# Kernel optimization log

Hardware: AMD Instinct MI355X
Metric: run time of the kernel (lower is better)

The kernel has to match this reference:

```python
"""Hybrid decoder trunk: DEPTH layers with parallel head groups (Hymba-style) that mix
three token mixers in every layer, followed by a gated conv-MLP channel mixer, all with
sandwich RMSNorm.

Per layer:
  h   = RMSNorm_pre(x)
  p   = h @ w_in  (one combined projection; columns split among head groups)
  pool group  (4 channel groups x 64): causal trailing mean over 2/4/8/16 positions minus token,
              per-group 64x64 linear map, per-channel scale
  conv group  (4 heads x 64): B * causal_dwconv3(C * u)
  attn group  (8 query heads / 2 kv heads x 64): sliding-window (128) GQA, NoPE, learned
              per-head attention sinks, banded 128-blocks
  x   = x + RMSNorm_post(concat(pool, conv, attn) @ w_o)
  x   = x + RMSNorm_post(W_down(silu(g) * v)),  [g, v] = causal_dwconv3(RMSNorm_pre(x) @ W_up) + b

Inputs: x (BATCH, SEQ, D_MODEL) float32 and per-layer parameters stacked on a leading DEPTH axis.
Output: (BATCH, SEQ, D_MODEL).
"""
import jax, jax.numpy as jnp
from jax import lax

D_MODEL = 1024
BATCH = 8
SEQ = 4096
DEPTH = 4

MIX_WIDTH = D_MODEL
POOL_WINDOWS = (2, 4, 8, 16)
N_POOL_GROUPS = 4
POOL_WIDTH = D_MODEL // 4
POOL_GROUP = POOL_WIDTH // N_POOL_GROUPS
CONV_WIDTH = D_MODEL // 4
CONV_K = 3
HEAD_DIM = 64
N_Q_HEADS = (D_MODEL // 2) // HEAD_DIM
N_KV_HEADS = 2
GQA_GROUP = N_Q_HEADS // N_KV_HEADS
Q_WIDTH = N_Q_HEADS * HEAD_DIM
KV_WIDTH = N_KV_HEADS * HEAD_DIM
WINDOW = 128
BLOCK = 128
IN_SIZES = (POOL_WIDTH, CONV_WIDTH, CONV_WIDTH, CONV_WIDTH, Q_WIDTH, KV_WIDTH, KV_WIDTH)
IN_WIDTH = POOL_WIDTH + 3 * CONV_WIDTH + Q_WIDTH + 2 * KV_WIDTH
D_FF = 2816
EPS = 1e-6
NEG_INF = -1e30


def rms_norm(x, g):
    xf = x.astype(jnp.float32)
    y = xf * lax.rsqrt(jnp.mean(xf * xf, axis=-1, keepdims=True) + EPS)
    return (y * g.astype(jnp.float32)).astype(x.dtype)


def causal_dwconv(u, w):
    k = w.shape[0]
    s = u.shape[1]
    up = jnp.pad(u, ((0, 0), (k - 1, 0), (0, 0)))
    y = up[:, 0:s, :] * w[0]
    for j in range(1, k):
        y = y + up[:, j:j + s, :] * w[j]
    return y


def pool_mixer(u, w_grp, scale):
    bn, s, _ = u.shape
    uf = u.astype(jnp.float32)
    cs = jnp.pad(jnp.cumsum(uf, axis=1), ((0, 0), (1, 0), (0, 0)))
    cnt_base = jnp.arange(1, s + 1, dtype=jnp.int32)
    outs = []
    for g, w in enumerate(POOL_WINDOWS):
        c = cs[:, :, g * POOL_GROUP:(g + 1) * POOL_GROUP]
        lagged = jnp.pad(c, ((0, 0), (w - 1, 0), (0, 0)))[:, :s, :]
        cnt = jnp.minimum(cnt_base, w).astype(jnp.float32)
        mean = (c[:, 1:, :] - lagged) / cnt[None, :, None]
        outs.append(mean - uf[:, :, g * POOL_GROUP:(g + 1) * POOL_GROUP])
    d = jnp.stack(outs, axis=2)
    y = jnp.einsum('bsgc,gcd->bsgd', d, w_grp.astype(jnp.float32)).reshape(bn, s, POOL_WIDTH)
    return (y * scale.astype(jnp.float32)).astype(u.dtype)


def swa_sink_attention(q, k, v, sinks):
    bn, s, _ = q.shape
    nb = s // BLOCK
    qb = q.reshape(bn, nb, BLOCK, N_KV_HEADS, GQA_GROUP, HEAD_DIM)
    kb = k.reshape(bn, nb, BLOCK, N_KV_HEADS, HEAD_DIM)
    vb = v.reshape(bn, nb, BLOCK, N_KV_HEADS, HEAD_DIM)
    pad = ((0, 0), (1, 0), (0, 0), (0, 0), (0, 0))
    kk = jnp.concatenate([jnp.pad(kb, pad)[:, :nb], kb], axis=2)
    vv = jnp.concatenate([jnp.pad(vb, pad)[:, :nb], vb], axis=2)
    scores = jnp.einsum('bnqhgd,bnkhd->bnhgqk', qb, kk,
                        preferred_element_type=jnp.float32) * (HEAD_DIM ** -0.5)
    blk = jnp.arange(nb, dtype=jnp.int32)[:, None, None] * BLOCK
    qpos = blk + jnp.arange(BLOCK, dtype=jnp.int32)[None, :, None]
    kpos = blk - BLOCK + jnp.arange(2 * BLOCK, dtype=jnp.int32)[None, None, :]
    diff = qpos - kpos
    mask = (diff >= 0) & (diff < WINDOW) & (kpos >= 0)
    scores = jnp.where(mask[None, :, None, None, :, :], scores, NEG_INF)
    sink = jnp.broadcast_to(
        sinks.astype(jnp.float32).reshape(1, 1, N_KV_HEADS, GQA_GROUP, 1, 1),
        scores.shape[:-1] + (1,))
    probs = jax.nn.softmax(jnp.concatenate([scores, sink], axis=-1), axis=-1)[..., :2 * BLOCK]
    out = jnp.einsum('bnhgqk,bnkhd->bnqhgd', probs.astype(vv.dtype), vv)
    return out.reshape(bn, s, Q_WIDTH)


def setup_inputs(seed: int = 0) -> dict:
    key = jax.random.key(seed)
    ks = jax.random.split(key, 16)
    f32 = jnp.float32

    def nrm(k, shape, scale):
        return jax.random.normal(k, shape, f32) * scale

    def gain(k, width):
        return 1.0 + 0.1 * jax.random.normal(k, (DEPTH, width), f32)

    return {
        "x": nrm(ks[0], (BATCH, SEQ, D_MODEL), 1.0),
        "norm_mix_pre": gain(ks[1], D_MODEL),
        "w_in": nrm(ks[2], (DEPTH, D_MODEL, IN_WIDTH), D_MODEL ** -0.5),
        "pool_w": nrm(ks[3], (DEPTH, N_POOL_GROUPS, POOL_GROUP, POOL_GROUP), POOL_GROUP ** -0.5),
        "pool_scale": gain(ks[4], POOL_WIDTH),
        "conv_w": nrm(ks[5], (DEPTH, CONV_K, CONV_WIDTH), CONV_K ** -0.5),
        "attn_sinks": nrm(ks[6], (DEPTH, N_Q_HEADS), 0.5),
        "w_o": nrm(ks[7], (DEPTH, MIX_WIDTH, D_MODEL), MIX_WIDTH ** -0.5),
        "norm_mix_post": gain(ks[8], D_MODEL),
        "norm_ffn_pre": gain(ks[9], D_MODEL),
        "ffn_w_up": nrm(ks[10], (DEPTH, D_MODEL, 2 * D_FF), D_MODEL ** -0.5),
        "ffn_conv_w": nrm(ks[11], (DEPTH, CONV_K, 2 * D_FF), CONV_K ** -0.5),
        "ffn_conv_b": nrm(ks[12], (DEPTH, 2 * D_FF), 0.02),
        "ffn_w_down": nrm(ks[13], (DEPTH, D_FF, D_MODEL), D_FF ** -0.5),
        "norm_ffn_post": gain(ks[14], D_MODEL),
    }


def reference(x, norm_mix_pre, w_in, pool_w, pool_scale, conv_w, attn_sinks, w_o,
              norm_mix_post, norm_ffn_pre, ffn_w_up, ffn_conv_w, ffn_conv_b, ffn_w_down,
              norm_ffn_post):
    offsets = []
    acc = 0
    for sz in IN_SIZES[:-1]:
        acc += sz
        offsets.append(acc)
    for l in range(DEPTH):
        h = rms_norm(x, norm_mix_pre[l])
        proj = jnp.einsum('bsd,de->bse', h, w_in[l])
        u_pool, g_b, g_c, u_conv, q, k, v = jnp.split(proj, offsets, axis=-1)
        y_pool = pool_mixer(u_pool, pool_w[l], pool_scale[l])
        y_conv = g_b * causal_dwconv(g_c * u_conv, conv_w[l])
        y_attn = swa_sink_attention(q, k, v, attn_sinks[l])
        mix = jnp.einsum('bse,ed->bsd', jnp.concatenate([y_pool, y_conv, y_attn], axis=-1), w_o[l])
        x = x + rms_norm(mix, norm_mix_post[l])
        h = rms_norm(x, norm_ffn_pre[l])
        up = causal_dwconv(jnp.einsum('bsd,df->bsf', h, ffn_w_up[l]), ffn_conv_w[l]) + ffn_conv_b[l]
        gate, val = jnp.split(up, 2, axis=-1)
        ff = jnp.einsum('bsf,fd->bsd', jax.nn.silu(gate) * val, ffn_w_down[l])
        x = x + rms_norm(ff, norm_ffn_post[l])
    return x
```

## Files before the change

### kernel.hip

```cpp
#include <hip/hip_runtime.h>
#include <hip/hip_cooperative_groups.h>
#include <cstdio>
#include <cstdint>
namespace cg = cooperative_groups;
namespace pg8 {
#define PG8_LAS __attribute__((address_space(3)))
typedef unsigned short bf16_t;
typedef short bf16x8 __attribute__((ext_vector_type(8)));
typedef float f32x4 __attribute__((ext_vector_type(4)));
typedef unsigned u32x4 __attribute__((ext_vector_type(4)));
constexpr int BM = 256, BK = 64, HALF = 128, HTB = HALF * BK * 2  , STAGE_BYTES = 8 * HTB, NXCD = 8, WGM = 8;

__host__ __device__ __forceinline__ int lds_byte(int r, int c) { const int st = (r >> 4) * 2 + (c >> 5), rr = r & 15, cc = c & 31, ob = rr * 64 + cc * 2; return st * 1024 + (ob ^ (((ob >> 9) & 1) << 5)); }
__host__ __device__ __forceinline__ void stage_rc(int b, int& R, int& C) { const int st = b / 1024, sb = b % 1024, swz = sb ^ (((sb >> 9) & 1) << 5); R = (st >> 1) * 16 + swz / 64; C = (st & 1) * 32 + (swz % 64) / 2; }
__host__ __device__ __forceinline__ int perm32(int rho) { const int n = rho >> 4, i = rho & 15; return 8 * (i >> 2) + 4 * n + (i & 3); }

struct Unit { int pm, pn; };
struct Gemm { const bf16_t* A; const bf16_t* Bt; int M, N, K; };

struct StaticOrder {
    int nM, nN, nwg, G, c;
    __host__ __device__ void init(int M, int N, int G_, int c_) { nM = M / BM; nN = N / BM; nwg = nM * nN; G = G_; c = c_; }
    __host__ __device__ bool next(int i, Unit& u) const {
        const long L = (long)i * G + c; if (L >= nwg) return false;
// ... 172 lines not shown
            if (last && has_next) S.a_ready(nxt);
            if constexpr (SP2) {
            PG8_LDB(B0, 0, 0); PG8_LDB(B1, 0, 1); PG8_SCHED; PG8_LDA(At, 0, 0); PG8_STAGE(PG8_SA(1, 1), a1 + hstep, voffA);
            PG8_WAIT_V(8); PG8_WAIT_L(0); PG8_BAR; PG8_MMA(0, 0, At, B0); PG8_MMA(0, 1, At, B1); PG8_BAR; PG8_SCHED;
            PG8_LDA(At, 0, 1); PG8_STAGE(PG8_SB(0, 0), b2, voffB); PG8_STAGE(PG8_SB(0, 1), b2 + hstep, voffB); PG8_STAGE(PG8_SA(0, 0), a2, voffA);
            PG8_WAIT_V(8); PG8_WAIT_L(0); PG8_BAR; PG8_MMA(1, 0, At, B0); PG8_MMA(1, 1, At, B1); PG8_BAR; PG8_SCHED;
            PG8_LDB(B0, 1, 0); PG8_LDB(B1, 1, 1); PG8_SCHED; PG8_LDA(At, 1, 0); PG8_STAGE(PG8_SA(0, 1), a2 + hstep, voffA);
            PG8_WAIT_V(8); PG8_WAIT_L(0); PG8_BAR; PG8_MMA(0, 0, At, B0); PG8_MMA(0, 1, At, B1); PG8_BAR; PG8_SCHED;
            PG8_LDA(At, 1, 1); PG8_STAGE(PG8_SB(1, 0), b3, voffB); PG8_STAGE(PG8_SB(1, 1), b3 + hstep, voffB); PG8_STAGE(PG8_SA(1, 0), a3, voffA);
            PG8_WAIT_V(8); PG8_WAIT_L(0); PG8_BAR; PG8_MMA(1, 0, At, B0); PG8_MMA(1, 1, At, B1); PG8_BAR; PG8_SCHED;
            } else {
            PG8_LDB(B0, 0, 0); PG8_SCHED; PG8_LDA(At, 0, 0); PG8_STAGE(PG8_SA(1, 1), a1 + hstep, voffA);
            PG8_WAIT_L(8); PG8_BAR; PG8_WAIT_L(0); PG8_MMA(0, 0, At, B0); PG8_BAR; PG8_SCHED;
            PG8_LDB(B1, 0, 1); PG8_STAGE(PG8_SB(0, 0), b2, voffB);
            PG8_BAR; PG8_WAIT_L(0); PG8_MMA(0, 1, At, B1); PG8_BAR;
            PG8_LDA(At, 0, 1); PG8_STAGE(PG8_SA(0, 0), a2, voffA);
            PG8_BAR; PG8_WAIT_L(0); PG8_MMA(1, 0, At, B0); PG8_BAR; PG8_SCHED;
            PG8_STAGE(PG8_SB(0, 1), b2 + hstep, voffB);
            PG8_WAIT_V(6); PG8_BAR; PG8_MMA(1, 1, At, B1); PG8_BAR;
            PG8_LDB(B0, 1, 0); PG8_SCHED; PG8_LDA(At, 1, 0); PG8_STAGE(PG8_SA(0, 1), a2 + hstep, voffA);
            PG8_WAIT_L(8); PG8_BAR; PG8_WAIT_L(0); PG8_MMA(0, 0, At, B0); PG8_BAR; PG8_SCHED;
            PG8_LDB(B1, 1, 1); PG8_STAGE(PG8_SB(1, 0), b3, voffB);
            PG8_BAR; PG8_WAIT_L(0); PG8_MMA(0, 1, At, B1); PG8_BAR;
            PG8_LDA(At, 1, 1); PG8_STAGE(PG8_SA(1, 0), a3, voffA);
            PG8_BAR; PG8_WAIT_L(0); PG8_MMA(1, 0, At, B0); PG8_BAR; PG8_SCHED;
            PG8_STAGE(PG8_SB(1, 1), b3 + hstep, voffB);
            PG8_WAIT_V(6); PG8_BAR; PG8_MMA(1, 1, At, B1); PG8_BAR;
            }
        }
        if constexpr (ALIGN_EPI) { if (wr == 0) PG8_BAR; }
        if constexpr (!Epi::AFTER_DRAIN) { E(acc, cur, wr, wc, fr, fq); S.done(cur); }
        if (!has_next) break;
#pragma unroll
        for (int a = 0; a < 2; ++a)
#pragma unroll
            for (int b = 0; b < 2; ++b)
#pragma unroll
                for (int m = 0; m < 4; ++m)
#pragma unroll
                    for (int n = 0; n < 2; ++n) acc[a][b][m][n] = (f32x4){0.f, 0.f, 0.f, 0.f};
        cur = nxt; cA = nA; cB = nB; ++ui;
        if constexpr (ALIGN_EPI) { if (wr == 1) PG8_BAR; }
    }
    PG8_WAIT_V(0);
    if constexpr (!ALIGN_EPI) { if (wr == 0) PG8_BAR; }
    PG8_BAR;
    if constexpr (Epi::AFTER_DRAIN) { E.fused(acc, cur, wr, wc, fr, fq, lds, wid, lane); S.done(cur); }
#undef PG8_SA
#undef PG8_SB
#undef PG8_STAGE
#undef PG8_LDA
#undef PG8_LDB
#undef PG8_MMA
#undef PG8_WAIT_V
#undef PG8_WAIT_L
#undef PG8_BAR
#undef PG8_SCHED
}
}

constexpr int NWAVES = 8;
constexpr int BATCH = 8, SEQ = 4096, D = 1024, DEPTH = 4, M = BATCH * SEQ;
constexpr int INW = 1792, FF = 2816, UPW = 2 * FF;
constexpr int C_GB = 256, C_GC = 512, C_UC = 768, C_Q = 1024, C_K = 1536, C_V = 1664;
constexpr float EPS = 1e-6f;
constexpr float LOG2E = 1.4426950408889634f;

constexpr size_t MiB = 1u << 20;
constexpr size_t WS_CTL = 0, CTL_ZERO_BYTES = 64 * 1024;
constexpr size_t WS_W = 1 * MiB;
constexpr size_t W_LAYER = 22 * MiB, W_IN = 0, W_O = (size_t)INW * D * 2, W_UP = W_O + (size_t)D * D * 2, W_DN = W_UP + (size_t)UPW * D * 2;
static_assert(W_DN + (size_t)D * FF * 2 <= W_LAYER, "weight layer map");
constexpr size_t WS_POOLT = 89 * MiB;
constexpr size_t WS_XN = 90 * MiB;
constexpr size_t WS_PROJ = 154 * MiB;
constexpr size_t WS_MIX = 266 * MiB;
constexpr size_t WS_H = 154 * MiB;
constexpr size_t WS_Y = 330 * MiB;
constexpr size_t WS_HEAD = 394 * MiB, WS_TAIL = 400 * MiB;
constexpr size_t WS_RSTD = 406 * MiB;
constexpr size_t WS_END = 407 * MiB;
static_assert(WS_PROJ + (size_t)M * INW * 2 <= WS_MIX && WS_H + (size_t)M * FF * 2 <= WS_Y && WS_HEAD + (size_t)128 * 2 * UPW * 4 <= WS_TAIL, "d_ws map");

constexpr int RING_BYTES = 131072, BND_OFF = RING_BYTES, MISC_OFF = BND_OFF + 8192, LDS_BYTES = 147456;

#define LAS __attribute__((address_space(3)))
typedef unsigned short bf16;
typedef unsigned v4u __attribute__((ext_vector_type(4)));
typedef unsigned v2u __attribute__((ext_vector_type(2)));
typedef float f32x4 __attribute__((ext_vector_type(4)));
typedef float f32x16 __attribute__((ext_vector_type(16)));
typedef short bf16x8 __attribute__((ext_vector_type(8)));
typedef short s16x4 __attribute__((ext_vector_type(4)));
#define LDS_WAIT() asm volatile("s_waitcnt lgkmcnt(0)" ::: "memory")
#define MFMA32(a, b, c) __builtin_amdgcn_mfma_f32_32x32x16_bf16((a), (b), (c), 0, 0, 0)

__device__ __forceinline__ unsigned f2bf(float f) { unsigned u = __builtin_bit_cast(unsigned, f); return (u + 0x7fffu + ((u >> 16) & 1u)) >> 16; }
__device__ __forceinline__ unsigned pk2(float lo, float hi) { return f2bf(lo) | (f2bf(hi) << 16); }
__device__ __forceinline__ float bf_lo(unsigned w) { return __builtin_bit_cast(float, w << 16); }
__device__ __forceinline__ float bf_hi(unsigned w) { return __builtin_bit_cast(float, w & 0xffff0000u); }
__device__ __forceinline__ int crow(int r, int hi) { return (r & 3) + 8 * (r >> 2) + 4 * hi; }
__device__ __forceinline__ float lane_xor(float v, int lane, int o) { return __builtin_bit_cast(float, __builtin_amdgcn_ds_bpermute((lane ^ o) << 2, __builtin_bit_cast(int, v))); }
__device__ __forceinline__ float wave_sum(float v, int lane) {
#pragma unroll
    for (int o = 1; o < 64; o <<= 1) v += lane_xor(v, lane, o);
    return v;
}

#define XB_TMO      128
#define XB_XCNT(j)  (256  + 64 * (j))
#define XB_XSUB(j)  (1280 + 64 * (j))
#define XB_XGEN(j)  (2304 + 64 * (j))
#define XB_TOP      3328
#define XB_TOPGEN   3392
#define XCD_BAR_WORDS 3456
#define XB_SPIN_CAP (1u << 18)

__device__ __forceinline__ unsigned xb_ld(unsigned* p)              { return __hip_atomic_load(p, __ATOMIC_RELAXED, __HIP_MEMORY_SCOPE_AGENT); }
__device__ __forceinline__ unsigned xb_add(unsigned* p, unsigned v) { return __hip_atomic_fetch_add(p, v, __ATOMIC_RELAXED, __HIP_MEMORY_SCOPE_AGENT); }
__device__ __forceinline__ unsigned xb_xcc_id() { return (unsigned)__builtin_amdgcn_s_getreg((3 << 11) | 20) & 0xFu; }
#define XB_SPIN(cond, bar) do { unsigned _sp = 0; while (cond) { __builtin_amdgcn_s_sleep(1); \
    if ((++_sp & 255u) == 0u) { if (xb_ld(&(bar)[XB_TMO])) break; if (_sp > XB_SPIN_CAP) { atomicAdd(&(bar)[XB_TMO], 1u); break; } } } } while (0)

struct XcdBarrier {
    unsigned* bar; unsigned x;
    volatile LAS unsigned* st;
};

__device__ __forceinline__ XcdBarrier xcd_barrier_post(unsigned* bar, volatile LAS unsigned* st) {
    XcdBarrier b; b.bar = bar; b.x = xb_xcc_id(); b.st = st;
    if (threadIdx.x == 0) (void)xb_add(&bar[XB_XCNT(b.x)], 1u);
    return b;
}
__device__ __forceinline__ void xcd_barrier_complete(unsigned* bar, unsigned x, unsigned& nloc, unsigned& nx) {
    const unsigned G = gridDim.x * gridDim.y * gridDim.z;
    unsigned sum, cnt, mine, sp = 0u;
    for (;;) {
        sum = 0u; cnt = 0u; mine = 0u;
#pragma unroll
        for (unsigned j = 0; j < 16; ++j) { const unsigned c = xb_ld(&bar[XB_XCNT(j)]); sum += c; cnt += (c > 0u) ? 1u : 0u; mine = (j == x) ? c : mine; }
        if (sum == G) break;
        __builtin_amdgcn_s_sleep(1);
        if ((++sp & 255u) == 0u) { if (xb_ld(&bar[XB_TMO])) break; if (sp > XB_SPIN_CAP) { atomicAdd(&bar[XB_TMO], 1u); break; } }
    }
    nloc = mine > 0u ? mine : 1u; nx = cnt > 0u ? cnt : 1u;
}

__device__ __forceinline__ void xcd_barrier(const XcdBarrier& b) {
    asm volatile("s_waitcnt vmcnt(0)" ::: "memory");
    __syncthreads();
    if (threadIdx.x == 0) {
        unsigned* bar = b.bar;
        __builtin_amdgcn_s_waitcnt(0);
        unsigned nloc = b.st[0], nx = b.st[1];
        if (nloc == 0u) { xcd_barrier_complete(bar, b.x, nloc, nx); b.st[0] = nloc; b.st[1] = nx; }
        const unsigned old = xb_add(&bar[XB_XSUB(b.x)], 1u);
        const unsigned gen = old / nloc;
        if (old + 1u == (gen + 1u) * nloc) {
            __builtin_amdgcn_fence(__ATOMIC_RELEASE, "agent");
            asm volatile("s_waitcnt vmcnt(0)" ::: "memory");
            const unsigned og = xb_add(&bar[XB_TOP], 1u);
            const unsigned tg = og / nx;
            if (og + 1u == (tg + 1u) * nx) xb_add(&bar[XB_TOPGEN], 1u);
            else XB_SPIN(xb_ld(&bar[XB_TOPGEN]) == tg, bar);
            __builtin_amdgcn_fence(__ATOMIC_ACQUIRE, "agent");
            xb_add(&bar[XB_XGEN(b.x)], 1u);
            asm volatile("s_waitcnt vmcnt(0)" ::: "memory");
        } else {
            XB_SPIN(xb_ld(&bar[XB_XGEN(b.x)]) == gen, bar);
            __builtin_amdgcn_fence(__ATOMIC_ACQUIRE, "agent");
            asm volatile("s_waitcnt vmcnt(0)" ::: "memory");
        }
    }
    __syncthreads();
}

struct Frame {
    LAS unsigned char* lds;
    int tid, lane, wave, G, bx;
    const float* in[15]; float* out; unsigned char* ws;
};

__device__ __forceinline__ void p0_item(const float* W, int K, int N, const float* gain, bf16* WT, int mode, LAS float* scr, int item, int lane) {
    const int nblk = N / 32, kb = item / nblk, nb = item % nblk, k0 = 64 * kb, n0 = 32 * nb;
#pragma unroll 8
    for (int i = 0; i < 32; ++i) { const int kk = 2 * i + (lane >> 5); const float gsc = gain ? gain[k0 + kk] : 1.0f; scr[kk * 33 + (lane & 31)] = W[(size_t)(k0 + kk) * N + n0 + (lane & 31)] * gsc; }
    LDS_WAIT(); asm volatile("" ::: "memory");
    int d0 = n0;
    if (mode == 1) { d0 = (n0 < FF) ? 256 * (n0 / 128) + (n0 % 128) : 256 * ((n0 - FF) / 128) + 128 + ((n0 - FF) % 128); }
    const int c = lane & 7;
#pragma unroll
    for (int j = 0; j < 4; ++j) { const int n = (lane >> 3) + 8 * j; const LAS float* s = scr + (8 * c) * 33 + n;
        v4u o; o.x = pk2(s[0 * 33], s[1 * 33]); o.y = pk2(s[2 * 33], s[3 * 33]); o.z = pk2(s[4 * 33], s[5 * 33]); o.w = pk2(s[6 * 33], s[7 * 33]);
        *(v4u*)(WT + (size_t)(d0 + n) * K + k0 + 8 * c) = o; }
    LDS_WAIT(); asm volatile("" ::: "memory");
}

__device__ __forceinline__ void x_row_to_bf16(int lane, const float* xrow, bf16* orow, float* rstd_out) {
    const f32x4* xr = (const f32x4*)xrow + lane;
    f32x4 v[4]; float s = 0.f;
#pragma unroll
    for (int j = 0; j < 4; ++j) { v[j] = xr[64 * j]; s += (v[j].x * v[j].x + v[j].y * v[j].y) + (v[j].z * v[j].z + v[j].w * v[j].w); }
    const float rstd = 1.0f / sqrtf(wave_sum(s, lane) * (1.f / D) + EPS);
    if (lane == 0) *rstd_out = rstd;
    v2u* o8 = (v2u*)orow + lane;
#pragma unroll
    for (int j = 0; j < 4; ++j) { v2u w; w.x = pk2(v[j].x, v[j].y); w.y = pk2(v[j].z, v[j].w); o8[64 * j] = w; }
}

__device__ __forceinline__ void p0_prologue(Frame& F) {
    LAS float* scr = (LAS float*)(F.lds + F.wave * 16384);
    const int gw = F.bx * NWAVES + F.wave, NGW = F.G * NWAVES;
    constexpr int I_IN = (D / 64) * (INW / 32), I_O = (D / 64) * (D / 32), I_UP = (D / 64) * (UPW / 32), I_DN = (FF / 64) * (D / 32), I_PL = 4 * 2;
    constexpr int I_LAYER = I_IN + I_O + I_UP + I_DN + I_PL;
    for (int it = gw; it < DEPTH * I_LAYER; it += NGW) {
        const int l = it / I_LAYER; int r = it % I_LAYER;
        unsigned char* wl = F.ws + WS_W + (size_t)l * W_LAYER;
        if (r < I_IN) { p0_item(F.in[2] + (size_t)l * D * INW, D, INW, F.in[1] + l * D, (bf16*)(wl + W_IN), 0, scr, r, F.lane); continue; } r -= I_IN;
        if (r < I_O) { p0_item(F.in[7] + (size_t)l * D * D, D, D, nullptr, (bf16*)(wl + W_O), 0, scr, r, F.lane); continue; } r -= I_O;
        if (r < I_UP) { p0_item(F.in[10] + (size_t)l * D * UPW, D, UPW, F.in[9] + l * D, (bf16*)(wl + W_UP), 1, scr, r, F.lane); continue; } r -= I_UP;
        if (r < I_DN) { p0_item(F.in[13] + (size_t)l * FF * D, FF, D, nullptr, (bf16*)(wl + W_DN), 0, scr, r, F.lane); continue; } r -= I_DN;
        { const int g = r >> 1; p0_item(F.in[3] + (size_t)(l * 4 + g) * 4096, 64, 64, nullptr, (bf16*)(F.ws + WS_POOLT) + (size_t)(l * 4 + g) * 4096, 0, scr, r & 1, F.lane); }
    }
    bf16* XN = (bf16*)(F.ws + WS_XN);
    float* RS = (float*)(F.ws + WS_RSTD);
    for (int m = gw; m < M; m += NGW) x_row_to_bf16(F.lane, F.in[0] + (size_t)m * D, XN + (size_t)m * D, RS + m);
}

__device__ __forceinline__ void post_rows(Frame& F, const bf16* Y, bf16* XB, const float* gain, float* RS, float* fout) {
    const int gw = F.bx * NWAVES + F.wave, NGW = F.G * NWAVES;
    f32x4 gv[4];
#pragma unroll
    for (int j = 0; j < 4; ++j) gv[j] = ((const f32x4*)gain)[F.lane + 64 * j];
    for (int m = gw; m < M; m += NGW) {
        const v2u* yr = (const v2u*)(Y + (size_t)m * D) + F.lane;
        v2u* br = (v2u*)(XB + (size_t)m * D) + F.lane;
        f32x4 yv[4], xv[4]; float s = 0.f;
#pragma unroll
        for (int j = 0; j < 4; ++j) { const v2u w = yr[64 * j], b = br[64 * j]; xv[j] = (f32x4){bf_lo(b.x), bf_hi(b.x), bf_lo(b.y), bf_hi(b.y)}; yv[j] = (f32x4){bf_lo(w.x), bf_hi(w.x), bf_lo(w.y), bf_hi(w.y)};
            s += (yv[j].x * yv[j].x + yv[j].y * yv[j].y) + (yv[j].z * yv[j].z + yv[j].w * yv[j].w); }
        const float rstd = 1.0f / sqrtf(wave_sum(s, F.lane) * (1.f / D) + EPS);
        float s2 = 0.f;
#pragma unroll
        for (int j = 0; j < 4; ++j) { xv[j] = xv[j] + yv[j] * rstd * gv[j];
            s2 += (xv[j].x * xv[j].x + xv[j].y * xv[j].y) + (xv[j].z * xv[j].z + xv[j].w * xv[j].w); }
        if (fout) {
            f32x4* orow = (f32x4*)(fout + (size_t)m * D) + F.lane;
#pragma unroll
            for (int j = 0; j < 4; ++j) orow[64 * j] = xv[j];
        } else {
            const float r2 = 1.0f / sqrtf(wave_sum(s2, F.lane) * (1.f / D) + EPS);
            if (F.lane == 0) RS[m] = r2;
#pragma unroll
            for (int j = 0; j < 4; ++j) { v2u w; w.x = pk2(xv[j].x, xv[j].y); w.y = pk2(xv[j].z, xv[j].w); br[64 * j] = w; }
        }
    }
}

__device__ __forceinline__ void ld8(const bf16* p, float (&v)[8]) {
    const v4u w = *(const v4u*)p;
    v[0] = bf_lo(w.x); v[1] = bf_hi(w.x); v[2] = bf_lo(w.y); v[3] = bf_hi(w.y); v[4] = bf_lo(w.z); v[5] = bf_hi(w.z); v[6] = bf_lo(w.w); v[7] = bf_hi(w.w);
}
constexpr int KS_STRIDE = 72, VT_STRIDE = 264, VT_OFF = 256 * KS_STRIDE * 2;
__device__ __forceinline__ void attn_unit(Frame& F, int b, int nb, int hk, const bf16* PROJ, bf16* MIX, const float* sinks) {
    LAS bf16* Ks = (LAS bf16*)F.lds; LAS bf16* Vt = (LAS bf16*)(F.lds + VT_OFF);
    const int lane = F.lane, r = lane & 31, h = lane >> 5;
#pragma unroll
    for (int i = 0; i < 4; ++i) {
        const int idx = F.tid + 512 * i, row = idx >> 3, ch = idx & 7;
        int pos = nb * 128 - 128 + row; if (pos < 0) pos += 128;
        const bf16* src = PROJ + (size_t)(b * SEQ + pos) * INW + hk * 64 + ch * 8;
        const v4u kv = *(const v4u*)(src + C_K), vv = *(const v4u*)(src + C_V);
        *(LAS v4u*)(Ks + row * KS_STRIDE + ch * 8) = kv;
        LAS bf16* vd = Vt + (ch * 8) * VT_STRIDE + row;
        vd[0 * VT_STRIDE] = (bf16)(vv.x & 0xffffu); vd[1 * VT_STRIDE] = (bf16)(vv.x >> 16);
        vd[2 * VT_STRIDE] = (bf16)(vv.y & 0xffffu); vd[3 * VT_STRIDE] = (bf16)(vv.y >> 16);
        vd[4 * VT_STRIDE] = (bf16)(vv.z & 0xffffu); vd[5 * VT_STRIDE] = (bf16)(vv.z >> 16);
        vd[6 * VT_STRIDE] = (bf16)(vv.w & 0xffffu); vd[7 * VT_STRIDE] = (bf16)(vv.w >> 16);
    }
    __syncthreads();
    const int g = F.wave >> 1, head = hk * 4 + g;
    const float sink2 = sinks[head] * LOG2E;
    for (int qq = 0; qq < 2; ++qq) {
        const int qt = 2 * (F.wave & 1) + qq, i0 = 32 * qt;
        const size_t qrow = (size_t)b * SEQ + nb * 128 + i0 + r;
        bf16x8 qf[4];
#pragma unroll
        for (int ks = 0; ks < 4; ++ks) qf[ks] = *(const bf16x8*)(PROJ + qrow * INW + C_Q + head * 64 + 16 * ks + 8 * h);
        f32x16 s[5];
#pragma unroll
        for (int kt = 0; kt < 5; ++kt) {
            f32x16 a = {};
#pragma unroll
            for (int ks = 0; ks < 4; ++ks) { const bf16x8 kf = *(const LAS bf16x8*)(Ks + (32 * (qt + kt) + r) * KS_STRIDE + 16 * ks + 8 * h); a = MFMA32(kf, qf[ks], a); }
            s[kt] = a;
        }
        const int iq = i0 + r; float mx = -1e30f;
#pragma unroll
        for (int kt = 0; kt < 5; ++kt)
#pragma unroll
            for (int i = 0; i < 16; ++i) { const int j = 32 * (qt + kt) + crow(i, h);
                const bool valid = (j > iq) && (j <= iq + 128) && (nb > 0 || j >= 128);
                const float v = valid ? s[kt][i] * (0.125f * LOG2E) : -1e30f; s[kt][i] = v; mx = fmaxf(mx, v); }
        mx = fmaxf(mx, lane_xor(mx, lane, 32)); mx = fmaxf(mx, sink2);
        float sum = 0.f;
#pragma unroll
        for (int kt = 0; kt < 5; ++kt)
#pragma unroll
            for (int i = 0; i < 16; ++i) { const float p = __builtin_amdgcn_exp2f(s[kt][i] - mx); s[kt][i] = p; sum += p; }
        sum += lane_xor(sum, lane, 32); sum += __builtin_amdgcn_exp2f(sink2 - mx);
        const float inv = 1.0f / sum;
        f32x16 o[2] = {{}, {}};
#pragma unroll
        for (int kt = 0; kt < 5; ++kt)
#pragma unroll
            for (int st = 0; st < 2; ++st) {
                v4u pw; pw.x = pk2(s[kt][8 * st + 0], s[kt][8 * st + 1]); pw.y = pk2(s[kt][8 * st + 2], s[kt][8 * st + 3]);
                pw.z = pk2(s[kt][8 * st + 4], s[kt][8 * st + 5]); pw.w = pk2(s[kt][8 * st + 6], s[kt][8 * st + 7]);
                const bf16x8 pb = __builtin_bit_cast(bf16x8, pw);
#pragma unroll
                for (int db = 0; db < 2; ++db) {
                    const LAS bf16* vp = Vt + (32 * db + r) * VT_STRIDE + 32 * (qt + kt) + 16 * st + 4 * h;
                    const s16x4 lo = *(const LAS s16x4*)vp, hi = *(const LAS s16x4*)(vp + 8);
                    const bf16x8 va = __builtin_shufflevector(lo, hi, 0, 1, 2, 3, 4, 5, 6, 7);
                    o[db] = MFMA32(va, pb, o[db]);
                }
            }
        bf16* orow = MIX + qrow * D + 512 + head * 64;
#pragma unroll
        for (int db = 0; db < 2; ++db)
#pragma unroll
            for (int g4 = 0; g4 < 4; ++g4) { v2u w; w.x = pk2(o[db][4 * g4] * inv, o[db][4 * g4 + 1] * inv); w.y = pk2(o[db][4 * g4 + 2] * inv, o[db][4 * g4 + 3] * inv);
                *(v2u*)(orow + 32 * db + 8 * g4 + 4 * h) = w; }
    }
    __syncthreads();
}

constexpr int DL_STRIDE = 264;
__device__ __forceinline__ void pc_unit(Frame& F, int tok0, int l, const bf16* PROJ, bf16* MIX) {
    LAS bf16* Dl = (LAS bf16*)F.lds;
    const int s0 = tok0 % SEQ;
    const float* cw = F.in[5] + (size_t)l * 3 * 256;
#pragma unroll 1
    for (int i = 0; i < 4; ++i) {
        const int idx = F.tid + 512 * i, tk = idx >> 5, ch = idx & 31, grp = ch >> 3, w = 2 << grp;
        const int s = s0 + tk; const size_t row = (size_t)tok0 + tk;
        float u[8], acc[8]; ld8(PROJ + row * INW + ch * 8, u);
#pragma unroll
        for (int e = 0; e < 8; ++e) acc[e] = u[e];
        const int n = (s + 1 < w) ? s + 1 : w;
        for (int k = 1; k < n; ++k) { float t[8]; ld8(PROJ + (row - k) * INW + ch * 8, t);
#pragma unroll
            for (int e = 0; e < 8; ++e) acc[e] += t[e]; }
        const float rn = 1.0f / (float)n;
        v4u dw; dw.x = pk2(acc[0] * rn - u[0], acc[1] * rn - u[1]); dw.y = pk2(acc[2] * rn - u[2], acc[3] * rn - u[3]);
        dw.z = pk2(acc[4] * rn - u[4], acc[5] * rn - u[5]); dw.w = pk2(acc[6] * rn - u[6], acc[7] * rn - u[7]);
        *(LAS v4u*)(Dl + tk * DL_STRIDE + ch * 8) = dw;
        float y[8];
#pragma unroll
        for (int e = 0; e < 8; ++e) y[e] = 0.f;
#pragma unroll
        for (int j = 0; j < 3; ++j) {
            if (s - 2 + j >= 0) { float gc[8], uc[8]; const bf16* p = PROJ + (row - 2 + j) * INW + ch * 8; ld8(p + C_GC, gc); ld8(p + C_UC, uc);
                const f32x4 wa = *(const f32x4*)(cw + j * 256 + ch * 8), wb = *(const f32x4*)(cw + j * 256 + ch * 8 + 4);
#pragma unroll
                for (int e = 0; e < 4; ++e) { y[e] += wa[e] * gc[e] * uc[e]; y[4 + e] += wb[e] * gc[4 + e] * uc[4 + e]; } }
        }
        float gb[8]; ld8(PROJ + row * INW + C_GB + ch * 8, gb);
        v4u ow; ow.x = pk2(gb[0] * y[0], gb[1] * y[1]); ow.y = pk2(gb[2] * y[2], gb[3] * y[3]); ow.z = pk2(gb[4] * y[4], gb[5] * y[5]); ow.w = pk2(gb[6] * y[6], gb[7] * y[7]);
        *(v4u*)(MIX + row * D + 256 + ch * 8) = ow;
    }
    __syncthreads();
    {
        const int lane = F.lane, r = lane & 31, h = lane >> 5, tt = F.wave & 1, grp = F.wave >> 1;
        const bf16* PT = (const bf16*)(F.ws + WS_POOLT) + (size_t)(l * 4 + grp) * 4096;
        const float* psc = F.in[4] + (size_t)l * 256 + grp * 64;
        bf16x8 df[4];
#pragma unroll
        for (int ks = 0; ks < 4; ++ks) df[ks] = *(const LAS bf16x8*)(Dl + (32 * tt + r) * DL_STRIDE + 64 * grp + 16 * ks + 8 * h);
#pragma unroll
        for (int db = 0; db < 2; ++db) {
            f32x16 a = {};
#pragma unroll
            for (int ks = 0; ks < 4; ++ks) { const bf16x8 wf = *(const bf16x8*)(PT + (32 * db + r) * 64 + 16 * ks + 8 * h); a = MFMA32(wf, df[ks], a); }
            bf16* orow = MIX + ((size_t)tok0 + 32 * tt + r) * D + grp * 64 + 32 * db;
#pragma unroll
            for (int g4 = 0; g4 < 4; ++g4) { const f32x4 sc = *(const f32x4*)(psc + 32 * db + 8 * g4 + 4 * h);
                v2u w; w.x = pk2(a[4 * g4] * sc[0], a[4 * g4 + 1] * sc[1]); w.y = pk2(a[4 * g4 + 2] * sc[2], a[4 * g4 + 3] * sc[3]);
                *(v2u*)(orow + 8 * g4 + 4 * h) = w; }
        }
    }
    __syncthreads();
}

__device__ __forceinline__ void mixer_phase(Frame& F, int l) {
    const bf16* PROJ = (const bf16*)(F.ws + WS_PROJ); bf16* MIX = (bf16*)(F.ws + WS_MIX);
    const float* sinks = F.in[6] + l * 8;
    for (int u = F.bx; u < BATCH * 32 * 2; u += F.G) { const int hk = u & 1, nb = (u >> 1) & 31, b = u >> 6; attn_unit(F, b, nb, hk, PROJ, MIX, sinks); }
    for (int u = F.bx; u < M / 64; u += F.G) pc_unit(F, u * 64, l, PROJ, MIX);
}

__device__ __forceinline__ void fixup_phase(Frame& F, int l) {
    const float* head = (const float*)(F.ws + WS_HEAD); const float* tail = (const float*)(F.ws + WS_TAIL);
    const float* cw = F.in[11] + (size_t)l * 3 * UPW; const float* cb = F.in[12] + (size_t)l * UPW;
    bf16* H = (bf16*)(F.ws + WS_H);
    const int nth = F.G * NWAVES * 64;
    for (int idx = F.bx * (NWAVES * 64) + F.tid; idx < 128 * 2 * (FF / 4); idx += nth) {
        const int pm = idx / (2 * (FF / 4)), rem = idx % (2 * (FF / 4)), r = rem / (FF / 4), f = 4 * (rem % (FF / 4));
        if ((pm & 15) == 0) continue;
        f32x4 y[2];
#pragma unroll
        for (int hf = 0; hf < 2; ++hf) { const int c = hf * FF + f;
            const f32x4 cur = *(const f32x4*)(head + ((size_t)pm * 2 + r) * UPW + c);
            const f32x4 t0 = *(const f32x4*)(tail + ((size_t)(pm - 1) * 2 + 0) * UPW + c), t1 = *(const f32x4*)(tail + ((size_t)(pm - 1) * 2 + 1) * UPW + c);
            const f32x4 h0 = *(const f32x4*)(head + ((size_t)pm * 2 + 0) * UPW + c);
            const f32x4 p1 = r == 0 ? t1 : h0, p2 = r == 0 ? t0 : t1;
            const f32x4 w0 = *(const f32x4*)(cw + c), w1 = *(const f32x4*)(cw + UPW + c), w2 = *(const f32x4*)(cw + 2 * UPW + c), bb = *(const f32x4*)(cb + c);
            y[hf] = w2 * cur + w1 * p1 + w0 * p2 + bb; }
        float hv[4];
#pragma unroll
        for (int j = 0; j < 4; ++j) { const float g = y[0][j]; hv[j] = g * __builtin_amdgcn_rcpf(1.0f + __builtin_amdgcn_exp2f(-LOG2E * g)) * y[1][j]; }
        v2u w; w.x = pk2(hv[0], hv[1]); w.y = pk2(hv[2], hv[3]);
        *(v2u*)(H + ((size_t)pm * 256 + r) * FF + f) = w;
    }
}

#ifndef MK_MULTI
#define MK_MULTI 0
#endif
constexpr int N_PHASES = 1 + 8 * DEPTH;
struct Args { const float* in[15]; float* out; unsigned char* ws; int ph_lo, ph_hi; };
__global__ void __launch_bounds__(NWAVES * 64, 2) mk_fwd(Args args) {
    extern __shared__ __attribute__((aligned(16))) unsigned char lds[];
    cg::grid_group grid = cg::this_grid();
    int tid_c = threadIdx.x; unsigned char* ws_c = args.ws;
    volatile LAS unsigned* MISC = (volatile LAS unsigned*)((LAS unsigned char*)lds + MISC_OFF);
    if (threadIdx.x < 32) MISC[threadIdx.x] = 0u;
    __syncthreads();
    XcdBarrier bar; bar.bar = (unsigned*)(args.ws + WS_CTL); bar.x = 0; bar.st = nullptr;
    if (args.ph_hi - args.ph_lo > 1) bar = xcd_barrier_post((unsigned*)(args.ws + WS_CTL), MISC);
    for (int ph = args.ph_lo; ph < args.ph_hi; ++ph) {
        Frame F;
        asm volatile("" : "+v"(tid_c)); F.tid = tid_c;
        asm volatile("" : "+s"(ws_c)); F.ws = ws_c;
        F.lds = (LAS unsigned char*)lds;
        F.lane = F.tid & 63; F.wave = __builtin_amdgcn_readfirstlane(F.tid >> 6);
        F.G = gridDim.x; F.bx = blockIdx.x;
#pragma unroll
        for (int i = 0; i < 15; ++i) F.in[i] = args.in[i];
        F.out = args.out;
        bf16* XN = (bf16*)(F.ws + WS_XN); bf16* PROJ = (bf16*)(F.ws + WS_PROJ); bf16* MIX = (bf16*)(F.ws + WS_MIX); bf16* HB = (bf16*)(F.ws + WS_H); bf16* Y = (bf16*)(F.ws + WS_Y);
        if (ph == 0) { p0_prologue(F); }
        else {
            const int l = (ph - 1) >> 3, k = (ph - 1) & 7;
            unsigned char* wl = F.ws + WS_W + (size_t)l * W_LAYER;
            if (k == 0 || k == 2 || k == 6) {
                pg8::Gemm g; pg8::EpiBf16 E;
                if (k == 0) { g = pg8::Gemm{XN, (const bf16*)(wl + W_IN), M, INW, D}; E = pg8::EpiBf16{PROJ, INW, (const float*)(F.ws + WS_RSTD)}; }
                else if (k == 2) { g = pg8::Gemm{MIX, (const bf16*)(wl + W_O), M, D, D}; E = pg8::EpiBf16{Y, D}; }
                else { g = pg8::Gemm{HB, (const bf16*)(wl + W_DN), M, D, FF}; E = pg8::EpiBf16{Y, D, nullptr}; }
                pg8::StaticOrder S; S.init(M, g.N, F.G, F.bx);
                pg8::gemm_phase<pg8::EpiBf16, pg8::StaticOrder, true, true>(F.lds, g, S, E, F.tid);
            } else if (k == 1) {
                mixer_phase(F, l);
            } else if (k == 3 || k == 7) {
                const float* gain = (k == 3 ? F.in[8] : F.in[14]) + (size_t)l * D;
                post_rows(F, Y, XN, gain, (float*)(F.ws + WS_RSTD), (k == 7 && l == DEPTH - 1) ? F.out : (float*)nullptr);
            } else if (k == 4) {
                pg8::Gemm g{XN, (const bf16*)(wl + W_UP), M, UPW, D};
                pg8::EpiUpConv E{HB, F.in[11] + (size_t)l * 3 * UPW, F.in[12] + (size_t)l * UPW, (float*)(F.ws + WS_HEAD), (float*)(F.ws + WS_TAIL), (PG8_LAS float*)(F.lds + BND_OFF), (const float*)(F.ws + WS_RSTD)};
                pg8::StaticOrder S; S.init(M, UPW, F.G, F.bx);
                pg8::gemm_phase<pg8::EpiUpConv, pg8::StaticOrder, true, true>(F.lds, g, S, E, F.tid);
            } else {
                fixup_phase(F, l);
            }
        }
        if (ph + 1 < args.ph_hi) { if (args.ph_hi > 100000) grid.sync(); else xcd_barrier(bar); }
    }
}

extern "C" void kernel_launch(void* const* d_in, const int* in_sizes, int n_in, void* d_out, int out_size, void* d_ws, size_t ws_size, hipStream_t stream) {
    static int grid = 0;
    if (grid == 0) {
        if (n_in != 15 || out_size != M * D || ws_size < WS_END) { fprintf(stderr, "kernel_launch: unexpected problem (n_in %d, out %d, ws %zu); nothing launched\n", n_in, out_size, ws_size); grid = -1; return; }
        int dev = 0, cus = 0, per_cu = 0;
        if (hipGetDevice(&dev) != hipSuccess || hipDeviceGetAttribute(&cus, hipDeviceAttributeMultiprocessorCount, dev) != hipSuccess) { grid = -1; return; }
        if (hipFuncSetAttribute((const void*)mk_fwd, hipFuncAttributeMaxDynamicSharedMemorySize, LDS_BYTES) != hipSuccess) { fprintf(stderr, "kernel_launch: hipFuncSetAttribute failed\n"); grid = -1; return; }
        if (hipOccupancyMaxActiveBlocksPerMultiprocessor(&per_cu, (const void*)mk_fwd, NWAVES * 64, LDS_BYTES) != hipSuccess || per_cu < 1) { fprintf(stderr, "kernel_launch: occupancy query says %d\n", per_cu); per_cu = 1; }
        (void)hipGetLastError();
        grid = cus * per_cu;
    }
    if (grid < 0) return;
    if (hipMemsetAsync((char*)d_ws + WS_CTL, 0, CTL_ZERO_BYTES, stream) != hipSuccess) { fprintf(stderr, "kernel_launch: memset failed\n"); return; }
    Args a{};
    for (int i = 0; i < 15; ++i) a.in[i] = (const float*)d_in[i];
    a.out = (float*)d_out; a.ws = (unsigned char*)d_ws;
#if MK_MULTI
    for (int ph = 0; ph < N_PHASES; ++ph) { a.ph_lo = ph; a.ph_hi = ph + 1; hipLaunchKernelGGL(mk_fwd, dim3(grid), dim3(NWAVES * 64), LDS_BYTES, stream, a); }
#else
    a.ph_lo = 0; a.ph_hi = N_PHASES;
    void* kargs[] = {&a};
    hipError_t e = hipLaunchCooperativeKernel((const void*)mk_fwd, dim3(grid), dim3(NWAVES * 64), kargs, LDS_BYTES, stream);
    if (e != hipSuccess) fprintf(stderr, "kernel_launch: cooperative launch failed: %s (grid %d)\n", hipGetErrorString(e), grid);
#endif
}
```

Measured before the change: 3.979 ms.

## Stage pool inputs in LDS, enlarge pool/conv tiles, tidy attention softmax and bf16 packing

```diff
diff --git a/kernel.hip b/kernel.hip
--- a/kernel.hip
+++ b/kernel.hip
@@ -278,7 +278,7 @@
 constexpr size_t WS_END = 407 * MiB;
 static_assert(WS_PROJ + (size_t)M * INW * 2 <= WS_MIX && WS_H + (size_t)M * FF * 2 <= WS_Y && WS_HEAD + (size_t)128 * 2 * UPW * 4 <= WS_TAIL, "d_ws map");
 
-constexpr int RING_BYTES = 131072, BND_OFF = RING_BYTES, MISC_OFF = BND_OFF + 8192, LDS_BYTES = 147456;
+constexpr int RING_BYTES = 131072, BND_OFF = RING_BYTES, LDS_BYTES = 147456, MISC_OFF = LDS_BYTES - 128;
 
 #define LAS __attribute__((address_space(3)))
 typedef unsigned short bf16;
@@ -292,7 +292,8 @@
 #define MFMA32(a, b, c) __builtin_amdgcn_mfma_f32_32x32x16_bf16((a), (b), (c), 0, 0, 0)
 
 __device__ __forceinline__ unsigned f2bf(float f) { unsigned u = __builtin_bit_cast(unsigned, f); return (u + 0x7fffu + ((u >> 16) & 1u)) >> 16; }
-__device__ __forceinline__ unsigned pk2(float lo, float hi) { return f2bf(lo) | (f2bf(hi) << 16); }
+typedef float f32x2_t __attribute__((ext_vector_type(2))); typedef __bf16 bf16x2_t __attribute__((ext_vector_type(2)));
+__device__ __forceinline__ unsigned pk2(float lo, float hi) { f32x2_t v = {lo, hi}; bf16x2_t b = __builtin_convertvector(v, bf16x2_t); return __builtin_bit_cast(unsigned, b); }
 __device__ __forceinline__ float bf_lo(unsigned w) { return __builtin_bit_cast(float, w << 16); }
 __device__ __forceinline__ float bf_hi(unsigned w) { return __builtin_bit_cast(float, w & 0xffff0000u); }
 __device__ __forceinline__ int crow(int r, int hi) { return (r & 3) + 8 * (r >> 2) + 4 * hi; }
@@ -379,7 +380,7 @@
 
 __device__ __forceinline__ void p0_item(const float* W, int K, int N, const float* gain, bf16* WT, int mode, LAS float* scr, int item, int lane) {
     const int nblk = N / 32, kb = item / nblk, nb = item % nblk, k0 = 64 * kb, n0 = 32 * nb;
-#pragma unroll 8
+#pragma unroll
     for (int i = 0; i < 32; ++i) { const int kk = 2 * i + (lane >> 5); const float gsc = gain ? gain[k0 + kk] : 1.0f; scr[kk * 33 + (lane & 31)] = W[(size_t)(k0 + kk) * N + n0 + (lane & 31)] * gsc; }
     LDS_WAIT(); asm volatile("" ::: "memory");
     int d0 = n0;
@@ -474,15 +475,21 @@
         vd[4 * VT_STRIDE] = (bf16)(vv.z & 0xffffu); vd[5 * VT_STRIDE] = (bf16)(vv.z >> 16);
         vd[6 * VT_STRIDE] = (bf16)(vv.w & 0xffffu); vd[7 * VT_STRIDE] = (bf16)(vv.w >> 16);
     }
-    __syncthreads();
     const int g = F.wave >> 1, head = hk * 4 + g;
     const float sink2 = sinks[head] * LOG2E;
+    bf16x8 qfa[2][4];
+#pragma unroll
+    for (int qq = 0; qq < 2; ++qq) { const size_t qrow = (size_t)b * SEQ + nb * 128 + 32 * (2 * (F.wave & 1) + qq) + r;
+#pragma unroll
+        for (int ks = 0; ks < 4; ++ks) qfa[qq][ks] = *(const bf16x8*)(PROJ + qrow * INW + C_Q + head * 64 + 16 * ks + 8 * h); }
+    __syncthreads();
+#pragma unroll 1
     for (int qq = 0; qq < 2; ++qq) {
         const int qt = 2 * (F.wave & 1) + qq, i0 = 32 * qt;
+        bf16x8 qf[4];
+#pragma unroll
+        for (int ks = 0; ks < 4; ++ks) qf[ks] = qq ? qfa[1][ks] : qfa[0][ks];
         const size_t qrow = (size_t)b * SEQ + nb * 128 + i0 + r;
-        bf16x8 qf[4];
-#pragma unroll
-        for (int ks = 0; ks < 4; ++ks) qf[ks] = *(const bf16x8*)(PROJ + qrow * INW + C_Q + head * 64 + 16 * ks + 8 * h);
         f32x16 s[5];
 #pragma unroll
         for (int kt = 0; kt < 5; ++kt) {
@@ -491,19 +498,22 @@
             for (int ks = 0; ks < 4; ++ks) { const bf16x8 kf = *(const LAS bf16x8*)(Ks + (32 * (qt + kt) + r) * KS_STRIDE + 16 * ks + 8 * h); a = MFMA32(kf, qf[ks], a); }
             s[kt] = a;
         }
-        const int iq = i0 + r; float mx = -1e30f;
+        float mx = -1e30f;
+#pragma unroll
+        for (int kt = 0; kt < 5; ++kt) {
+            const bool tile_ok = (nb > 0) || (qt + kt >= 4);
+#pragma unroll
+            for (int i = 0; i < 16; ++i) { const int jj = crow(i, h);
+                bool valid = tile_ok; if (kt == 0) valid = valid && (jj > r); if (kt == 4) valid = valid && (jj <= r);
+                const float v = valid ? s[kt][i] : -1e30f; s[kt][i] = v; mx = fmaxf(mx, v); }
+        }
+        constexpr float SC = 0.125f * LOG2E;
+        mx = fmaxf(mx, lane_xor(mx, lane, 32)); mx = fmaxf(mx * SC, sink2);
+        float sum = 0.f;
 #pragma unroll
         for (int kt = 0; kt < 5; ++kt)
 #pragma unroll
-            for (int i = 0; i < 16; ++i) { const int j = 32 * (qt + kt) + crow(i, h);
-                const bool valid = (j > iq) && (j <= iq + 128) && (nb > 0 || j >= 128);
-                const float v = valid ? s[kt][i] * (0.125f * LOG2E) : -1e30f; s[kt][i] = v; mx = fmaxf(mx, v); }
-        mx = fmaxf(mx, lane_xor(mx, lane, 32)); mx = fmaxf(mx, sink2);
-        float sum = 0.f;
-#pragma unroll
-        for (int kt = 0; kt < 5; ++kt)
-#pragma unroll
-            for (int i = 0; i < 16; ++i) { const float p = __builtin_amdgcn_exp2f(s[kt][i] - mx); s[kt][i] = p; sum += p; }
+            for (int i = 0; i < 16; ++i) { const float p = __builtin_amdgcn_exp2f(__builtin_fmaf(s[kt][i], SC, -mx)); s[kt][i] = p; sum += p; }
         sum += lane_xor(sum, lane, 32); sum += __builtin_amdgcn_exp2f(sink2 - mx);
         const float inv = 1.0f / sum;
         f32x16 o[2] = {{}, {}};
@@ -532,58 +542,83 @@
     __syncthreads();
 }
 
-constexpr int DL_STRIDE = 264;
+constexpr int DL_STRIDE = 264, PC_TOK = 128, DL_OFF = (PC_TOK + 16) * DL_STRIDE * 2;
+static_assert(DL_OFF + PC_TOK * DL_STRIDE * 2 <= MISC_OFF, "pool/conv LDS map");
 __device__ __forceinline__ void pc_unit(Frame& F, int tok0, int l, const bf16* PROJ, bf16* MIX) {
-    LAS bf16* Dl = (LAS bf16*)F.lds;
+    LAS bf16* Ul = (LAS bf16*)F.lds; LAS bf16* Dl = (LAS bf16*)(F.lds + DL_OFF);
     const int s0 = tok0 % SEQ;
     const float* cw = F.in[5] + (size_t)l * 3 * 256;
+#pragma unroll
+    for (int i = 0; i < 9; ++i) {
+        const int idx = F.tid + 512 * i, rr = idx >> 5, ch = idx & 31;
+        v4u w = (v4u){0u, 0u, 0u, 0u};
+        if (s0 + rr - 16 >= 0) w = *(const v4u*)(PROJ + ((size_t)tok0 + rr - 16) * INW + ch * 8);
+        *(LAS v4u*)(Ul + rr * DL_STRIDE + ch * 8) = w;
+    }
+#pragma unroll 4
+    for (int i = 0; i < 8; ++i) {
+        const int idx = F.tid + 512 * i, tk = idx >> 5, ch = idx & 31;
+        const int s = s0 + tk; const size_t row = (size_t)tok0 + tk;
+        float y[8];
+#pragma unroll
+        for (int e = 0; e < 8; ++e) y[e] = 0.f;
+#pragma unroll
+        for (int j = 0; j < 3; ++j) {
+            if (s - 2 + j >= 0) { float gc[8], uc[8]; const bf16* p = PROJ + (row - 2 + j) * INW + ch * 8; ld8(p + C_GC, gc); ld8(p + C_UC, uc);
+                const f32x4 wa = *(const f32x4*)(cw + j * 256 + ch * 8), wb = *(const f32x4*)(cw + j * 256 + ch * 8 + 4);
+#pragma unroll
+                for (int e = 0; e < 4; ++e) { y[e] += wa[e] * gc[e] * uc[e]; y[4 + e] += wb[e] * gc[4 + e] * uc[4 + e]; } }
+        }
+        float gb[8]; ld8(PROJ + row * INW + C_GB + ch * 8, gb);
+        v4u ow; ow.x = pk2(gb[0] * y[0], gb[1] * y[1]); ow.y = pk2(gb[2] * y[2], gb[3] * y[3]); ow.z = pk2(gb[4] * y[4], gb[5] * y[5]); ow.w = pk2(gb[6] * y[6], gb[7] * y[7]);
+        *(v4u*)(MIX + row * D + 256 + ch * 8) = ow;
+    }
+    __syncthreads();
 #pragma unroll 1
-    for (int i = 0; i < 4; ++i) {
+    for (int i = 0; i < 8; ++i) {
         const int idx = F.tid + 512 * i, tk = idx >> 5, ch = idx & 31, grp = ch >> 3, w = 2 << grp;
-        const int s = s0 + tk; const size_t row = (size_t)tok0 + tk;
-        float u[8], acc[8]; ld8(PROJ + row * INW + ch * 8, u);
+        const int s = s0 + tk;
+        float u[8], acc[8];
+        { const v4u q = *(const LAS v4u*)(Ul + (tk + 16) * DL_STRIDE + ch * 8);
+          u[0] = bf_lo(q.x); u[1] = bf_hi(q.x); u[2] = bf_lo(q.y); u[3] = bf_hi(q.y); u[4] = bf_lo(q.z); u[5] = bf_hi(q.z); u[6] = bf_lo(q.w); u[7] = bf_hi(q.w); }
 #pragma unroll
         for (int e = 0; e < 8; ++e) acc[e] = u[e];
+#pragma unroll
+        for (int k = 1; k < 16; ++k) { if (k < w) { const v4u q = *(const LAS v4u*)(Ul + (tk + 16 - k) * DL_STRIDE + ch * 8);
+            acc[0] += bf_lo(q.x); acc[1] += bf_hi(q.x); acc[2] += bf_lo(q.y); acc[3] += bf_hi(q.y); acc[4] += bf_lo(q.z); acc[5] += bf_hi(q.z); acc[6] += bf_lo(q.w); acc[7] += bf_hi(q.w); } }
         const int n = (s + 1 < w) ? s + 1 : w;
-        for (int k = 1; k < n; ++k) { float t[8]; ld8(PROJ + (row - k) * INW + ch * 8, t);
-#pragma unroll
-            for (int e = 0; e < 8; ++e) acc[e] += t[e]; }
         const float rn = 1.0f / (float)n;
         v4u dw; dw.x = pk2(acc[0] * rn - u[0], acc[1] * rn - u[1]); dw.y = pk2(acc[2] * rn - u[2], acc[3] * rn - u[3]);
         dw.z = pk2(acc[4] * rn - u[4], acc[5] * rn - u[5]); dw.w = pk2(acc[6] * rn - u[6], acc[7] * rn - u[7]);
         *(LAS v4u*)(Dl + tk * DL_STRIDE + ch * 8) = dw;
-        float y[8];
-#pragma unroll
-        for (int e = 0; e < 8; ++e) y[e] = 0.f;
-#pragma unroll
-        for (int j = 0; j < 3; ++j) {
-            if (s - 2 + j >= 0) { float gc[8], uc[8]; const bf16* p = PROJ + (row - 2 + j) * INW + ch * 8; ld8(p + C_GC, gc); ld8(p + C_UC, uc);
-                const f32x4 wa = *(const f32x4*)(cw + j * 256 + ch * 8), wb = *(const f32x4*)(cw + j * 256 + ch * 8 + 4);
-#pragma unroll
-                for (int e = 0; e < 4; ++e) { y[e] += wa[e] * gc[e] * uc[e]; y[4 + e] += wb[e] * gc[4 + e] * uc[4 + e]; } }
-        }
-        float gb[8]; ld8(PROJ + row * INW + C_GB + ch * 8, gb);
-        v4u ow; ow.x = pk2(gb[0] * y[0], gb[1] * y[1]); ow.y = pk2(gb[2] * y[2], gb[3] * y[3]); ow.z = pk2(gb[4] * y[4], gb[5] * y[5]); ow.w = pk2(gb[6] * y[6], gb[7] * y[7]);
-        *(v4u*)(MIX + row * D + 256 + ch * 8) = ow;
     }
     __syncthreads();
     {
-        const int lane = F.lane, r = lane & 31, h = lane >> 5, tt = F.wave & 1, grp = F.wave >> 1;
+        const int lane = F.lane, r = lane & 31, h = lane >> 5, grp = F.wave >> 1;
         const bf16* PT = (const bf16*)(F.ws + WS_POOLT) + (size_t)(l * 4 + grp) * 4096;
         const float* psc = F.in[4] + (size_t)l * 256 + grp * 64;
-        bf16x8 df[4];
-#pragma unroll
-        for (int ks = 0; ks < 4; ++ks) df[ks] = *(const LAS bf16x8*)(Dl + (32 * tt + r) * DL_STRIDE + 64 * grp + 16 * ks + 8 * h);
-#pragma unroll
-        for (int db = 0; db < 2; ++db) {
-            f32x16 a = {};
-#pragma unroll
-            for (int ks = 0; ks < 4; ++ks) { const bf16x8 wf = *(const bf16x8*)(PT + (32 * db + r) * 64 + 16 * ks + 8 * h); a = MFMA32(wf, df[ks], a); }
-            bf16* orow = MIX + ((size_t)tok0 + 32 * tt + r) * D + grp * 64 + 32 * db;
-#pragma unroll
-            for (int g4 = 0; g4 < 4; ++g4) { const f32x4 sc = *(const f32x4*)(psc + 32 * db + 8 * g4 + 4 * h);
-                v2u w; w.x = pk2(a[4 * g4] * sc[0], a[4 * g4 + 1] * sc[1]); w.y = pk2(a[4 * g4 + 2] * sc[2], a[4 * g4 + 3] * sc[3]);
-                *(v2u*)(orow + 8 * g4 + 4 * h) = w; }
+        bf16x8 wf[2][4];
+#pragma unroll
+        for (int db = 0; db < 2; ++db)
+#pragma unroll
+            for (int ks = 0; ks < 4; ++ks) wf[db][ks] = *(const bf16x8*)(PT + (32 * db + r) * 64 + 16 * ks + 8 * h);
+#pragma unroll 1
+        for (int t2 = 0; t2 < 2; ++t2) {
+            const int tt = 2 * (F.wave & 1) + t2;
+            bf16x8 df[4];
+#pragma unroll
+            for (int ks = 0; ks < 4; ++ks) df[ks] = *(const LAS bf16x8*)(Dl + (32 * tt + r) * DL_STRIDE + 64 * grp + 16 * ks + 8 * h);
+#pragma unroll
+            for (int db = 0; db < 2; ++db) {
+                f32x16 a = {};
+#pragma unroll
+                for (int ks = 0; ks < 4; ++ks) a = MFMA32(wf[db][ks], df[ks], a);
+                bf16* orow = MIX + ((size_t)tok0 + 32 * tt + r) * D + grp * 64 + 32 * db;
+#pragma unroll
+                for (int g4 = 0; g4 < 4; ++g4) { const f32x4 sc = *(const f32x4*)(psc + 32 * db + 8 * g4 + 4 * h);
+                    v2u w; w.x = pk2(a[4 * g4] * sc[0], a[4 * g4 + 1] * sc[1]); w.y = pk2(a[4 * g4 + 2] * sc[2], a[4 * g4 + 3] * sc[3]);
+                    *(v2u*)(orow + 8 * g4 + 4 * h) = w; }
+            }
         }
     }
     __syncthreads();
@@ -593,7 +628,7 @@
     const bf16* PROJ = (const bf16*)(F.ws + WS_PROJ); bf16* MIX = (bf16*)(F.ws + WS_MIX);
     const float* sinks = F.in[6] + l * 8;
     for (int u = F.bx; u < BATCH * 32 * 2; u += F.G) { const int hk = u & 1, nb = (u >> 1) & 31, b = u >> 6; attn_unit(F, b, nb, hk, PROJ, MIX, sinks); }
-    for (int u = F.bx; u < M / 64; u += F.G) pc_unit(F, u * 64, l, PROJ, MIX);
+    for (int u = F.bx; u < M / PC_TOK; u += F.G) pc_unit(F, u * PC_TOK, l, PROJ, MIX);
 }
 
 __device__ __forceinline__ void fixup_phase(Frame& F, int l) {
@@ -626,10 +661,15 @@
 #endif
 constexpr int N_PHASES = 1 + 8 * DEPTH;
 struct Args { const float* in[15]; float* out; unsigned char* ws; int ph_lo, ph_hi; };
-__global__ void __launch_bounds__(NWAVES * 64, 2) mk_fwd(Args args) {
+__global__ void __launch_bounds__(NWAVES * 64, 2) mk_fwd(const float* __restrict__ i0, const float* __restrict__ i1, const float* __restrict__ i2, const float* __restrict__ i3, const float* __restrict__ i4,
+        const float* __restrict__ i5, const float* __restrict__ i6, const float* __restrict__ i7, const float* __restrict__ i8, const float* __restrict__ i9, const float* __restrict__ i10,
+        const float* __restrict__ i11, const float* __restrict__ i12, const float* __restrict__ i13, const float* __restrict__ i14, float* out_p, unsigned char* ws_p, int ph_lo_p, int ph_hi_p) {
+    Args args; args.in[0] = i0; args.in[1] = i1; args.in[2] = i2; args.in[3] = i3; args.in[4] = i4; args.in[5] = i5; args.in[6] = i6; args.in[7] = i7; args.in[8] = i8; args.in[9] = i9;
+    args.in[10] = i10; args.in[11] = i11; args.in[12] = i12; args.in[13] = i13; args.in[14] = i14; args.out = out_p; args.ws = ws_p; args.ph_lo = ph_lo_p; args.ph_hi = ph_hi_p;
     extern __shared__ __attribute__((aligned(16))) unsigned char lds[];
     cg::grid_group grid = cg::this_grid();
-    int tid_c = threadIdx.x; unsigned char* ws_c = args.ws;
+    typedef __attribute__((address_space(1))) unsigned char gu8;
+    int tid_c = threadIdx.x; gu8* ws_c = (gu8*)args.ws;
     volatile LAS unsigned* MISC = (volatile LAS unsigned*)((LAS unsigned char*)lds + MISC_OFF);
     if (threadIdx.x < 32) MISC[threadIdx.x] = 0u;
     __syncthreads();
@@ -638,7 +678,7 @@
     for (int ph = args.ph_lo; ph < args.ph_hi; ++ph) {
         Frame F;
         asm volatile("" : "+v"(tid_c)); F.tid = tid_c;
-        asm volatile("" : "+s"(ws_c)); F.ws = ws_c;
+        asm volatile("" : "+s"(ws_c)); F.ws = (unsigned char*)ws_c;
         F.lds = (LAS unsigned char*)lds;
         F.lane = F.tid & 63; F.wave = __builtin_amdgcn_readfirstlane(F.tid >> 6);
         F.G = gridDim.x; F.bx = blockIdx.x;
@@ -692,10 +732,10 @@
     for (int i = 0; i < 15; ++i) a.in[i] = (const float*)d_in[i];
     a.out = (float*)d_out; a.ws = (unsigned char*)d_ws;
 #if MK_MULTI
-    for (int ph = 0; ph < N_PHASES; ++ph) { a.ph_lo = ph; a.ph_hi = ph + 1; hipLaunchKernelGGL(mk_fwd, dim3(grid), dim3(NWAVES * 64), LDS_BYTES, stream, a); }
+    for (int ph = 0; ph < N_PHASES; ++ph) { a.ph_lo = ph; a.ph_hi = ph + 1; hipLaunchKernelGGL(mk_fwd, dim3(grid), dim3(NWAVES * 64), LDS_BYTES, stream, a.in[0], a.in[1], a.in[2], a.in[3], a.in[4], a.in[5], a.in[6], a.in[7], a.in[8], a.in[9], a.in[10], a.in[11], a.in[12], a.in[13], a.in[14], a.out, a.ws, a.ph_lo, a.ph_hi); }
 #else
     a.ph_lo = 0; a.ph_hi = N_PHASES;
-    void* kargs[] = {&a};
+    void* kargs[] = {&a.in[0], &a.in[1], &a.in[2], &a.in[3], &a.in[4], &a.in[5], &a.in[6], &a.in[7], &a.in[8], &a.in[9], &a.in[10], &a.in[11], &a.in[12], &a.in[13], &a.in[14], &a.out, &a.ws, &a.ph_lo, &a.ph_hi};
     hipError_t e = hipLaunchCooperativeKernel((const void*)mk_fwd, dim3(grid), dim3(NWAVES * 64), kargs, LDS_BYTES, stream);
     if (e != hipSuccess) fprintf(stderr, "kernel_launch: cooperative launch failed: %s (grid %d)\n", hipGetErrorString(e), grid);
 #endif
```

After: 3.889 ms. 2.3% less time.
